# Optimization experiments

Hardware: AMD Instinct MI355X
Metric: run time of the kernel (lower is better)

## Reference

```python
"""Two layers of a hybrid autoregressive decoder (parallel head groups: GLA linear attention + multi-scale causal pooling mixer, dense SwiGLU FFN, pre-RMSNorm), run for a prompt group and a sample group with shared weights.

Inputs:
  x_prompt   (BATCH, SEQ, D_MODEL)        new sequences, positions 0..SEQ-1
  x_sample   (DEC_BATCH, DEC_SEQ, D_MODEL) new tokens at positions PAST_LEN..PAST_LEN+DEC_SEQ-1
  state_gla  (DEPTH, DEC_BATCH, GLA_HEADS, GLA_DK, GLA_DV)  GLA recurrent matrix state
  state_pool (DEPTH, DEC_BATCH, POOL_BUF, POOL_WIDTH)       last 15 pooling-input rows
  weights (leading DEPTH axis where per-layer)
Outputs (tuple):
  y_prompt          (BATCH, SEQ, D_MODEL)
  y_sample          (DEC_BATCH, DEC_SEQ, D_MODEL)
  state_gla_prompt  (DEPTH, BATCH, GLA_HEADS, GLA_DK, GLA_DV)
  state_pool_prompt (DEPTH, BATCH, POOL_BUF, POOL_WIDTH)
  state_gla_sample  (DEPTH, DEC_BATCH, GLA_HEADS, GLA_DK, GLA_DV)
  state_pool_sample (DEPTH, DEC_BATCH, POOL_BUF, POOL_WIDTH)
"""
import math
import jax
import jax.numpy as jnp
from jax import lax

D_MODEL = 2048
BATCH = 4
SEQ = 2048
DEPTH = 2
DEC_BATCH = 128
DEC_SEQ = 8
PAST_LEN = 16384

EPS = 1e-6
GLA_WIDTH = D_MODEL // 2
GLA_HEADS = 4
GLA_DV = GLA_WIDTH // GLA_HEADS
GLA_DK = GLA_DV // 2
GLA_LOWRANK = 16
GK_NORM = 16.0
GLA_CHUNK = 64
POOL_WIDTH = D_MODEL - GLA_WIDTH
POOL_WINDOWS = (2, 4, 8, 16)
POOL_GROUPS = 4
POOL_GC = POOL_WIDTH // POOL_GROUPS
POOL_BUF = 15
D_FF = ((8 * D_MODEL // 3 + 255) // 256) * 256
Q_END = GLA_HEADS * GLA_DK
K_END = Q_END + GLA_HEADS * GLA_DK
V_END = K_END + GLA_WIDTH
G_END = V_END + GLA_WIDTH
GK_END = G_END + GLA_LOWRANK
IN_WIDTH = GK_END + POOL_WIDTH


def rmsnorm(x, g):
    xf = x.astype(jnp.float32)
    r = lax.rsqrt(jnp.mean(xf * xf, axis=-1, keepdims=True) + EPS)
    return (xf * r).astype(x.dtype) * g


def gla(q, k, v, gk, s0):
    """Gated linear attention, per-token causal recurrence
    S_t = diag(a_t) S_{t-1} + k_t^T v_t ; o_t = q_t S_t, evaluated in chunks.
    q, k, gk: (B,T,H,DK); v: (B,T,H,DV); s0: (B,H,DK,DV). gk = log a_t."""
    B, T = q.shape[0], q.shape[1]
    c = math.gcd(T, GLA_CHUNK)
    n = T // c

    def split(a):
        return a.reshape(B, n, c, a.shape[2], a.shape[3]).transpose(1, 0, 3, 2, 4)

    qc, kc, vc, gc = split(q), split(k), split(v), split(gk)
    causal = jnp.tril(jnp.ones((c, c), dtype=bool))[:, :, None]

    def step(S, inp):
        qi, ki, vi, gi = inp
        b = jnp.cumsum(gi.astype(jnp.float32), axis=2)
        diff = b[:, :, :, None, :] - b[:, :, None, :, :]
        decay = jnp.exp(jnp.where(causal, diff, -jnp.inf))
        scores = jnp.einsum('bhid,bhjd,bhijd->bhij', qi.astype(jnp.float32), ki.astype(jnp.float32), decay)
        o_intra = jnp.einsum('bhij,bhjv->bhiv', scores, vi.astype(jnp.float32))
        o_inter = jnp.einsum('bhid,bhdv->bhiv', qi.astype(jnp.float32) * jnp.exp(b), S)
        b_last = b[:, :, -1:, :]
        k_dec = ki.astype(jnp.float32) * jnp.exp(b_last - b)
        S_new = jnp.exp(b_last[:, :, 0, :])[..., None] * S + jnp.einsum('bhjd,bhjv->bhdv', k_dec, vi.astype(jnp.float32))
        return S_new, o_intra + o_inter

    S_fin, o = lax.scan(step, s0.astype(jnp.float32), (qc, kc, vc, gc))
    o = o.transpose(1, 0, 3, 2, 4).reshape(B, T, GLA_HEADS, GLA_DV)
    return o.astype(q.dtype), S_fin.astype(s0.dtype)


def pool_mixer(u, buf, pos0, w_pool, pool_scale):
    """Multi-scale causal pooling: group i takes the trailing mean over POOL_WINDOWS[i]
    positions (cumulative-sum form, count clipped at the sequence start) minus the token,
    then a per-group linear map and per-channel scale. u: (B,T,POOL_WIDTH), buf: (B,POOL_BUF,POOL_WIDTH)."""
    B, T = u.shape[0], u.shape[1]
    ext = jnp.concatenate([buf.astype(u.dtype), u], axis=1)
    cs = jnp.cumsum(ext.astype(jnp.float32), axis=1)
    cs = jnp.pad(cs, ((0, 0), (1, 0), (0, 0)))
    pos = pos0 + jnp.arange(T)
    outs = []
    for i, w in enumerate(POOL_WINDOWS):
        lo, hi = i * POOL_GC, (i + 1) * POOL_GC
        s = cs[:, POOL_BUF + 1:POOL_BUF + 1 + T, lo:hi] - cs[:, POOL_BUF + 1 - w:POOL_BUF + 1 - w + T, lo:hi]
        cnt = jnp.minimum(w, pos + 1).astype(jnp.float32)[None, :, None]
        outs.append(s / cnt - u[..., lo:hi].astype(jnp.float32))
    d = jnp.stack(outs, axis=2).astype(u.dtype)
    y = jnp.einsum('btgc,gcd->btgd', d, w_pool).reshape(B, T, POOL_WIDTH) * pool_scale
    return y, ext[:, -POOL_BUF:]


def mixer(h, s_gla, buf, pos0, w_in, w_gk_up, b_gk, gla_norm, w_pool, pool_scale, w_out):
    B, T = h.shape[0], h.shape[1]
    proj = h @ w_in
    q = proj[..., :Q_END].reshape(B, T, GLA_HEADS, GLA_DK) * (GLA_DK ** -0.5)
    k = proj[..., Q_END:K_END].reshape(B, T, GLA_HEADS, GLA_DK)
    v = proj[..., K_END:V_END].reshape(B, T, GLA_HEADS, GLA_DV)
    g = proj[..., V_END:G_END]
    gk_lr = proj[..., G_END:GK_END]
    u = proj[..., GK_END:]
    gk = jax.nn.log_sigmoid((gk_lr @ w_gk_up + b_gk).astype(jnp.float32)) / GK_NORM
    gk = gk.reshape(B, T, GLA_HEADS, GLA_DK)
    o, s_new = gla(q, k, v, gk, s_gla)
    o = rmsnorm(o, gla_norm).reshape(B, T, GLA_WIDTH) * jax.nn.silu(g)
    p, buf_new = pool_mixer(u, buf, pos0, w_pool, pool_scale)
    out = jnp.concatenate([o, p.astype(o.dtype)], axis=-1) @ w_out
    return out, s_new, buf_new


def trunk(x, s_gla_all, buf_all, pos0, norm_mix, w_in, w_gk_up, b_gk, gla_norm, w_pool,
          pool_scale, w_out, norm_ffn, w_gate, w_up, w_down, norm_final):
    new_s, new_b = [], []
    for l in range(DEPTH):
        h = rmsnorm(x, norm_mix[l])
        m, s, b = mixer(h, s_gla_all[l], buf_all[l], pos0, w_in[l], w_gk_up[l], b_gk[l],
                        gla_norm[l], w_pool[l], pool_scale[l], w_out[l])
        x = x + m
        h = rmsnorm(x, norm_ffn[l])
        x = x + (jax.nn.silu(h @ w_gate[l]) * (h @ w_up[l])) @ w_down[l]
        new_s.append(s)
        new_b.append(b)
    return rmsnorm(x, norm_final), jnp.stack(new_s), jnp.stack(new_b)


def setup_inputs(seed: int = 0) -> dict:
    key = jax.random.key(seed)
    ks = jax.random.split(key, 20)
    f = jnp.float32
    nrm = lambda k, shape, s: jax.random.normal(k, shape, f) * s
    return {
        "x_prompt": nrm(ks[0], (BATCH, SEQ, D_MODEL), 1.0),
        "x_sample": nrm(ks[1], (DEC_BATCH, DEC_SEQ, D_MODEL), 1.0),
        "state_gla": nrm(ks[2], (DEPTH, DEC_BATCH, GLA_HEADS, GLA_DK, GLA_DV), 0.5),
        "state_pool": nrm(ks[3], (DEPTH, DEC_BATCH, POOL_BUF, POOL_WIDTH), 1.0),
        "norm_mix": 1.0 + nrm(ks[4], (DEPTH, D_MODEL), 0.01),
        "w_in": nrm(ks[5], (DEPTH, D_MODEL, IN_WIDTH), D_MODEL ** -0.5),
        "w_gk_up": nrm(ks[6], (DEPTH, GLA_LOWRANK, GLA_HEADS * GLA_DK), GLA_LOWRANK ** -0.5),
        "b_gk": nrm(ks[7], (DEPTH, GLA_HEADS * GLA_DK), 0.01),
        "gla_norm": 1.0 + nrm(ks[8], (DEPTH, GLA_DV), 0.01),
        "w_pool": nrm(ks[9], (DEPTH, POOL_GROUPS, POOL_GC, POOL_GC), POOL_GC ** -0.5),
        "pool_scale": 1.0 + nrm(ks[10], (DEPTH, POOL_WIDTH), 0.01),
        "w_out": nrm(ks[11], (DEPTH, D_MODEL, D_MODEL), D_MODEL ** -0.5),
        "norm_ffn": 1.0 + nrm(ks[12], (DEPTH, D_MODEL), 0.01),
        "w_gate": nrm(ks[13], (DEPTH, D_MODEL, D_FF), D_MODEL ** -0.5),
        "w_up": nrm(ks[14], (DEPTH, D_MODEL, D_FF), D_MODEL ** -0.5),
        "w_down": nrm(ks[15], (DEPTH, D_FF, D_MODEL), D_FF ** -0.5),
        "norm_final": 1.0 + nrm(ks[16], (D_MODEL,), 0.01),
    }


def reference(x_prompt, x_sample, state_gla, state_pool, norm_mix, w_in, w_gk_up, b_gk,
              gla_norm, w_pool, pool_scale, w_out, norm_ffn, w_gate, w_up, w_down, norm_final):
    s0_prompt = jnp.zeros((DEPTH, BATCH, GLA_HEADS, GLA_DK, GLA_DV), x_prompt.dtype)
    b0_prompt = jnp.zeros((DEPTH, BATCH, POOL_BUF, POOL_WIDTH), x_prompt.dtype)
    y_prompt, state_gla_prompt, state_pool_prompt = trunk(
        x_prompt, s0_prompt, b0_prompt, 0, norm_mix, w_in, w_gk_up, b_gk, gla_norm, w_pool,
        pool_scale, w_out, norm_ffn, w_gate, w_up, w_down, norm_final)
    y_sample, state_gla_sample, state_pool_sample = trunk(
        x_sample, state_gla, state_pool, PAST_LEN, norm_mix, w_in, w_gk_up, b_gk, gla_norm, w_pool,
        pool_scale, w_out, norm_ffn, w_gate, w_up, w_down, norm_final)
    return (y_prompt, y_sample, state_gla_prompt, state_pool_prompt, state_gla_sample, state_pool_sample)
```

## Files before the change

### kernel.hip

```cpp
#include <hip/hip_runtime.h>
#include <cstdio>
#include <cstdint>

#define LAS __attribute__((address_space(3)))
#define GAS __attribute__((address_space(1)))
typedef unsigned short bf16_t;
typedef short bf16x8 __attribute__((ext_vector_type(8)));
typedef float f32x4 __attribute__((ext_vector_type(4)));
typedef float f32x2 __attribute__((ext_vector_type(2)));
typedef unsigned u32x4 __attribute__((ext_vector_type(4)));
typedef unsigned u32x2 __attribute__((ext_vector_type(2)));
typedef __bf16 bf16x2_t __attribute__((ext_vector_type(2)));

constexpr int DM = 2048, NTOK = 9216, NPR = 8192, SEQ = 2048, DFF = 5632;
constexpr int INW = 4352, PLD = 4096;
constexpr int DK = 128, DV = 256, NCH = 32;
constexpr float EPS = 1e-6f;
constexpr int PC_Q = 0, PC_K = 512, PC_V = 1024, PC_G = 2048, PC_U = 3072;

constexpr size_t O_Y = 0, O_SGP = 18874368, O_SPP = 19922944, O_SGS = 20045824, O_SPS = 53600256, O_END = 57532416;

constexpr size_t MiB = 1u << 20;
constexpr size_t WS_CTL = 0, CTL_ZERO_BYTES = 1 * MiB;
constexpr size_t WS_SSP = 2 * MiB;
// ... 284 lines not shown
__device__ __forceinline__ void xcd_barrier(const XcdBarrier& b) {
    asm volatile("s_waitcnt vmcnt(0)" ::: "memory");
    __syncthreads();
    if (threadIdx.x == 0) {
        unsigned* bar = b.bar; unsigned bxid = b.x; asm volatile("" : "+s"(bar), "+s"(bxid));
        __builtin_amdgcn_s_waitcnt(0);
        unsigned nloc = b.st[0], nx = b.st[1];
        if (nloc == 0u) { xcd_barrier_complete(bar, bxid, nloc, nx); b.st[0] = nloc; b.st[1] = nx; }
        const unsigned old = xb_add(&bar[XB_XSUB(bxid)], 1u);
        const unsigned gen = old / nloc;
        if (old + 1u == (gen + 1u) * nloc) {
            __builtin_amdgcn_fence(__ATOMIC_RELEASE, "agent");
            asm volatile("s_waitcnt vmcnt(0)" ::: "memory");
            const unsigned og = xb_add(&bar[XB_TOP], 1u);
            const unsigned tg = og / nx;
            if (og + 1u == (tg + 1u) * nx) xb_add(&bar[XB_TOPGEN], 1u);
            else XB_SPIN(xb_ld(&bar[XB_TOPGEN]) == tg, bar);
            __builtin_amdgcn_fence(__ATOMIC_ACQUIRE, "agent");
            xb_add(&bar[XB_XGEN(bxid)], 1u);
            asm volatile("s_waitcnt vmcnt(0)" ::: "memory");
        } else {
            XB_SPIN(xb_ld(&bar[XB_XGEN(bxid)]) == gen, bar);
            __builtin_amdgcn_fence(__ATOMIC_ACQUIRE, "agent");
            asm volatile("s_waitcnt vmcnt(0)" ::: "memory");
        }
    }
    __syncthreads();
}

struct Args { const float* in[17]; float* out; unsigned char* ws; };
enum { I_XP = 0, I_XS, I_SG, I_SP, I_NMIX, I_WIN, I_WGK, I_BGK, I_GNORM, I_WPOOL, I_PSCALE, I_WOUT, I_NFFN, I_WGATE, I_WUP, I_WDOWN, I_NFIN };

__device__ __forceinline__ void transpose_item(const float* src, int ld, int nvalid, const float* kscale, float cscale, bf16_t* dst, int K, int k0, LAS float* scr, int lane) {
    const int c = lane & 31;
#pragma unroll 8
    for (int i = 0; i < 32; ++i) { const int kk = 2 * i + (lane >> 5); float v = 0.f;
        if (c < nvalid) { v = src[(size_t)(k0 + kk) * ld + c]; const float ks = kscale ? kscale[k0 + kk] : 1.f; v *= ks * cscale; }
        scr[kk * 33 + c] = v; }
    LDS_WAIT(); asm volatile("" ::: "memory");
    const int ch = lane & 7;
#pragma unroll
    for (int j = 0; j < 4; ++j) { const int n = (lane >> 3) + 8 * j; const LAS float* s = scr + (8 * ch) * 33 + n;
        u32x4 o; o.x = cvtpk(s[0 * 33], s[1 * 33]); o.y = cvtpk(s[2 * 33], s[3 * 33]); o.z = cvtpk(s[4 * 33], s[5 * 33]); o.w = cvtpk(s[6 * 33], s[7 * 33]);
        *(u32x4*)(dst + (size_t)n * K + k0 + 8 * ch) = o; }
    LDS_WAIT(); asm volatile("" ::: "memory");
}
constexpr int IT_IN = 32 * 136, IT_OUT = 32 * 64, IT_GU = 32 * 352, IT_DN = 88 * 64, IT_PL = 4 * 4 * 8, IT_LAYER = IT_IN + IT_OUT + IT_GU + IT_DN + IT_PL;
__device__ __forceinline__ void p0_prologue(const Args& a, LAS unsigned char* lds, int gw, int NGW, int wave) {
    const int lane = lane_id();
    LAS float* scr = (LAS float*)(lds + wave * 16384);
    for (int it = gw; it < 2 * IT_LAYER; it += NGW) {
        const int l = it / IT_LAYER; int r = it - l * IT_LAYER;
        unsigned char* wl = a.ws + WS_W + (size_t)l * W_LAYER;
        if (r < IT_IN) { const int kb = r / 136, nb = r - kb * 136, n0 = nb * 32;
            int sc, nv; if (n0 < 3072) { sc = n0; nv = 32; } else if (n0 < 4096) { sc = n0 + 16; nv = 32; } else if (n0 == 4096) { sc = 3072; nv = 16; } else { sc = 0; nv = 0; }
            transpose_item(a.in[I_WIN] + (size_t)l * DM * 4112 + sc, 4112, nv, a.in[I_NMIX] + l * DM, n0 < 512 ? 0.08838834764831845f : 1.f,
                           (bf16_t*)(wl + WO_IN) + (size_t)n0 * DM, DM, kb * 64, scr, lane); continue; } r -= IT_IN;
        if (r < IT_OUT) { const int kb = r / 64, nb = r - kb * 64, n0 = nb * 32;
            transpose_item(a.in[I_WOUT] + (size_t)l * DM * DM + n0, DM, 32, nullptr, 1.f, (bf16_t*)(wl + WO_OUT) + (size_t)n0 * DM, DM, kb * 64, scr, lane); continue; } r -= IT_OUT;
        if (r < IT_GU) { const int kb = r / 352, nb = r - kb * 352, n0 = nb * 32, t = n0 >> 8, rr = n0 & 255;
            const float* src = (rr < 128 ? a.in[I_WGATE] : a.in[I_WUP]) + (size_t)l * DM * DFF + 128 * t + (rr & 127);
            transpose_item(src, DFF, 32, a.in[I_NFFN] + l * DM, 1.f, (bf16_t*)(wl + WO_GU) + (size_t)n0 * DM, DM, kb * 64, scr, lane); continue; } r -= IT_GU;
        if (r < IT_DN) { const int kb = r / 64, nb = r - kb * 64, n0 = nb * 32;
            transpose_item(a.in[I_WDOWN] + (size_t)l * DFF * DM + n0, DM, 32, nullptr, 1.f, (bf16_t*)(wl + WO_DN) + (size_t)n0 * DFF, DFF, kb * 64, scr, lane); continue; } r -= IT_DN;
        { const int gi = r >> 5, q = r & 31, kb = q >> 3, nb = q & 7, n0 = nb * 32;
            transpose_item(a.in[I_WPOOL] + ((size_t)l * 4 + gi) * 65536 + n0, 256, 32, nullptr, 1.f, (bf16_t*)(wl + WO_PL) + (size_t)gi * 65536 + (size_t)n0 * 256, 256, kb * 64, scr, lane); }
    }
    bf16_t* xb = (bf16_t*)(a.ws + WS_XB); float* ssp = (float*)(a.ws + WS_SSP);
    for (int m = gw; m < NTOK; m += NGW) {
        const float* xr = (m < NPR) ? a.in[I_XP] + (size_t)m * DM : a.in[I_XS] + (size_t)(m - NPR) * DM;
        float ss = 0.f;
#pragma unroll
        for (int j = 0; j < 8; ++j) { const f32x4 v = ((const f32x4*)xr)[lane + 64 * j]; ss += (v.x * v.x + v.y * v.y) + (v.z * v.z + v.w * v.w);
            u32x2 w; w.x = cvtpk(v.x, v.y); w.y = cvtpk(v.z, v.w); ((u32x2*)(xb + (size_t)m * DM))[lane + 64 * j] = w; }
        ss = wave_sum(ss);
        if (lane < 32) ssp[(size_t)m * 32 + lane] = (lane == 0) ? ss : 0.f;
    }
}

__device__ __forceinline__ void gla_a_unit(const Args& a, int l, int unit, LAS unsigned char* lds, int wave) {
    const int lane = lane_id(), tid = wave * 64 + lane;
    const int bh = unit >> 5, c = unit & 31, b = bh >> 2, h = bh & 3, tok0 = b * SEQ + c * 64;
    const bf16_t* proj = (const bf16_t*)(a.ws + WS_PROJ); const float* gklr = (const float*)(a.ws + WS_GKLR);
    bf16_t* QT = (bf16_t*)(a.ws + WS_QT); bf16_t* KT = (bf16_t*)(a.ws + WS_KT); float* DEC = (float*)(a.ws + WS_DEC); float* UT = (float*)(a.ws + WS_UT);
    LAS float* Lgk = (LAS float*)(lds);
    LAS float* Lseg = (LAS float*)(lds + 4096);
    LAS bf16_t* Lkd = (LAS bf16_t*)(lds + 8192);
    LAS bf16_t* Lv = (LAS bf16_t*)(lds + 32768);
    if (tid < 256) ((LAS f32x4*)Lgk)[tid] = ((const f32x4*)(gklr + (size_t)tok0 * 16))[tid];
#pragma unroll
    for (int i = 0; i < 4; ++i) { const int p = tid + 512 * i, t = p >> 5, c16 = p & 31;
        const u32x4 v = *(const u32x4*)(proj + (size_t)(tok0 + t) * PLD + PC_V + h * DV + c16 * 8);
        LAS u32x2* d = (LAS u32x2*)(Lv + t * 260 + c16 * 8); d[0] = (u32x2){v.x, v.y}; d[1] = (u32x2){v.z, v.w}; }
    const int d = tid & 127, tq = tid >> 7;
    float w[16];
#pragma unroll
    for (int r = 0; r < 16; ++r) w[r] = a.in[I_WGK][(size_t)l * 16 * 512 + r * 512 + h * DK + d];
    const float bias = a.in[I_BGK][l * 512 + h * DK + d];
    unsigned short qv[16], kv[16];
#pragma unroll
    for (int i = 0; i < 16; ++i) { const size_t ro = (size_t)(tok0 + tq * 16 + i) * PLD + h * DK + d; qv[i] = proj[ro + PC_Q]; kv[i] = proj[ro + PC_K]; }
    __syncthreads();
    float bb[16]; float run = 0.f;
#pragma unroll
    for (int i = 0; i < 16; ++i) { const LAS f32x4* gp = (const LAS f32x4*)(Lgk + (tq * 16 + i) * 16); float x = bias;
#pragma unroll
        for (int r4 = 0; r4 < 4; ++r4) { const f32x4 g4 = gp[r4]; x += g4.x * w[4 * r4] + g4.y * w[4 * r4 + 1] + g4.z * w[4 * r4 + 2] + g4.w * w[4 * r4 + 3]; }
        run += logsig(x) * 0.0625f; bb[i] = run; }
    Lseg[tq * 128 + d] = run;
    __syncthreads();
    float off = 0.f, tot = 0.f;
#pragma unroll
    for (int q = 0; q < 4; ++q) { const float s = Lseg[q * 128 + d]; tot += s; if (q < tq) off += s; }
    unsigned kdp[8];
#pragma unroll
    for (int i = 0; i < 16; i += 2) { float kd2[2];
#pragma unroll
        for (int e = 0; e < 2; ++e) { const float bc = bb[i + e] + off, q = bf2f(qv[i + e]), k = bf2f(kv[i + e]);
            const size_t o = (size_t)(unit * 64 + tq * 16 + i + e) * DK + d;
            QT[o] = (bf16_t)(cvtpk(q * __expf(bc), 0.f) & 0xffffu); KT[o] = (bf16_t)(cvtpk(k * __expf(-bc), 0.f) & 0xffffu); kd2[e] = k * __expf(tot - bc); }
        kdp[i >> 1] = cvtpk(kd2[0], kd2[1]); }
    { LAS u32x4* kp = (LAS u32x4*)(Lkd + d * 72 + tq * 16); kp[0] = (u32x4){kdp[0], kdp[1], kdp[2], kdp[3]}; kp[1] = (u32x4){kdp[4], kdp[5], kdp[6], kdp[7]}; }
    if (tq == 0) DEC[(size_t)unit * DK + d] = __expf(tot);
    __syncthreads();
    const int dv0 = wave * 32, lr = lane & 15, lq = lane >> 4;
    bf16x8 vf[2][2];
#pragma unroll
    for (int mt = 0; mt < 2; ++mt)
#pragma unroll
        for (int ks = 0; ks < 2; ++ks)
#pragma unroll
            for (int j = 0; j < 8; ++j) vf[mt][ks][j] = (short)Lv[(ks * 32 + 8 * lq + j) * 260 + dv0 + mt * 16 + lr];
#pragma unroll
    for (int nt = 0; nt < 8; ++nt) {
        bf16x8 kf[2];
#pragma unroll
        for (int ks = 0; ks < 2; ++ks) kf[ks] = *(const LAS bf16x8*)(Lkd + (nt * 16 + lr) * 72 + ks * 32 + 8 * lq);
#pragma unroll
        for (int mt = 0; mt < 2; ++mt) { f32x4 acc = {0.f, 0.f, 0.f, 0.f};
#pragma unroll
            for (int ks = 0; ks < 2; ++ks) acc = __builtin_amdgcn_mfma_f32_16x16x32_bf16(kf[ks], vf[mt][ks], acc, 0, 0, 0);
            *(f32x4*)(UT + ((size_t)unit * DV + dv0 + mt * 16 + lr) * DK + nt * 16 + lq * 4) = acc; }
    }
    __syncthreads();
}

__device__ __forceinline__ void gla_sample_unit(const Args& a, int l, int unit, LAS unsigned char* lds, int wave) {
    const int lane = lane_id(), tid = wave * 64 + lane;
    const int b = unit >> 2, h = unit & 3, row0 = NPR + b * 8;
    const bf16_t* proj = (const bf16_t*)(a.ws + WS_PROJ); const float* gklr = (const float*)(a.ws + WS_GKLR); bf16_t* A2 = (bf16_t*)(a.ws + WS_A2);
    LAS float* Lgk = (LAS float*)(lds);
    LAS float* Lqt = (LAS float*)(lds + 1024);
    LAS float* Lkt = (LAS float*)(lds + 5120);
    LAS float* Lkd = (LAS float*)(lds + 9216);
    LAS float* Ldec = (LAS float*)(lds + 13312);
    LAS float* Lsc = (LAS float*)(lds + 13824);
    LAS float* Lo = (LAS float*)(lds + 16384);
    LAS float* Lv = (LAS float*)(lds + 81920);
    if (tid < 32) ((LAS f32x4*)Lgk)[tid] = ((const f32x4*)(gklr + (size_t)row0 * 16))[tid];
    __syncthreads();
    if (tid < 128) {
        const int d = tid; float w[16];
#pragma unroll
        for (int r = 0; r < 16; ++r) w[r] = a.in[I_WGK][(size_t)l * 16 * 512 + r * 512 + h * DK + d];
        const float bias = a.in[I_BGK][l * 512 + h * DK + d];
        float bb[8]; float run = 0.f;
#pragma unroll
        for (int t = 0; t < 8; ++t) { float x = bias;
#pragma unroll
            for (int r = 0; r < 16; ++r) x += Lgk[t * 16 + r] * w[r];
            run += logsig(x) * 0.0625f; bb[t] = run; }
#pragma unroll
        for (int t = 0; t < 8; ++t) { const size_t ro = (size_t)(row0 + t) * PLD + h * DK + d; const float q = bf2f(proj[ro + PC_Q]), k = bf2f(proj[ro + PC_K]);
            Lqt[d * 8 + t] = q * __expf(bb[t]); Lkt[t * 128 + d] = k * __expf(-bb[t]); Lkd[d * 8 + t] = k * __expf(run - bb[t]); }
        Ldec[d] = __expf(run);
    }
    __syncthreads();
    if (tid < 64) { const int i = tid >> 3, j = tid & 7; float s = 0.f;
        if (j <= i) for (int d = 0; d < 128; ++d) s += Lqt[d * 8 + i] * Lkt[j * 128 + d];
        Lsc[i * 8 + j] = s; }
    const int dv4 = lane * 4;
    f32x4 v[8];
#pragma unroll
    for (int t = 0; t < 8; ++t) { const u32x2 p = *(const u32x2*)(proj + (size_t)(row0 + t) * PLD + PC_V + h * DV + dv4); v[t] = (f32x4){bflo(p.x), bfhi(p.x), bflo(p.y), bfhi(p.y)}; }
    if (wave == 0) {
#pragma unroll
        for (int t = 0; t < 8; ++t) *(LAS f32x4*)(Lv + t * 256 + dv4) = v[t]; }
    const float* s0p = a.in[I_SG] + ((((size_t)l * 128 + b) * 4 + h) * DK) * DV;
    float* snp = a.out + O_SGS + ((((size_t)l * 128 + b) * 4 + h) * DK) * DV;
    f32x4 op[8];
#pragma unroll
    for (int t = 0; t < 8; ++t) op[t] = (f32x4){0.f, 0.f, 0.f, 0.f};
#pragma unroll 4
    for (int i = 0; i < 16; ++i) { const int dk = wave * 16 + i;
        const f32x4 s0 = *(const f32x4*)(s0p + (size_t)dk * DV + dv4);
        const f32x4 qa = *(const LAS f32x4*)(Lqt + dk * 8), qb = *(const LAS f32x4*)(Lqt + dk * 8 + 4);
        const f32x4 ka = *(const LAS f32x4*)(Lkd + dk * 8), kb = *(const LAS f32x4*)(Lkd + dk * 8 + 4);
        f32x4 sn = s0 * Ldec[dk];
        op[0] += qa.x * s0; op[1] += qa.y * s0; op[2] += qa.z * s0; op[3] += qa.w * s0; op[4] += qb.x * s0; op[5] += qb.y * s0; op[6] += qb.z * s0; op[7] += qb.w * s0;
        sn += ka.x * v[0]; sn += ka.y * v[1]; sn += ka.z * v[2]; sn += ka.w * v[3]; sn += kb.x * v[4]; sn += kb.y * v[5]; sn += kb.z * v[6]; sn += kb.w * v[7];
        *(f32x4*)(snp + (size_t)dk * DV + dv4) = sn; }
#pragma unroll
    for (int t = 0; t < 8; ++t) *(LAS f32x4*)(Lo + (wave * 8 + t) * 256 + dv4) = op[t];
    __syncthreads();
    { const int t = wave; f32x4 o = {0.f, 0.f, 0.f, 0.f};
#pragma unroll
        for (int w8 = 0; w8 < 8; ++w8) o += *(const LAS f32x4*)(Lo + (w8 * 8 + t) * 256 + dv4);
        for (int j = 0; j <= t; ++j) o += Lsc[t * 8 + j] * *(const LAS f32x4*)(Lv + j * 256 + dv4);
        float ss = (o.x * o.x + o.y * o.y) + (o.z * o.z + o.w * o.w); ss = wave_sum(ss);
        const float r = rsqrtf(ss * (1.0f / DV) + EPS);
        const u32x2 gp = *(const u32x2*)(proj + (size_t)(row0 + t) * PLD + PC_G + h * DV + dv4);
        const f32x4 gn = *(const f32x4*)(a.in[I_GNORM] + l * DV + dv4);
        const float o0 = o.x * r * gn.x * silu_f(bflo(gp.x)), o1 = o.y * r * gn.y * silu_f(bfhi(gp.x)), o2 = o.z * r * gn.z * silu_f(bflo(gp.y)), o3 = o.w * r * gn.w * silu_f(bfhi(gp.y));
        u32x2 w; w.x = cvtpk(o0, o1); w.y = cvtpk(o2, o3); *(u32x2*)(A2 + (size_t)(row0 + t) * DM + h * DV + dv4) = w; }
    __syncthreads();
}

__device__ __forceinline__ void pool_d_phase(const Args& a, int l, int NT, int bx, int wave) {
    const int gtid = bx * 512 + wave * 64 + lane_id();
    const bf16_t* proj = (const bf16_t*)(a.ws + WS_PROJ); bf16_t* DP = (bf16_t*)(a.ws + WS_DP);
    const float* spool = a.in[I_SP] + (size_t)l * 128 * 15 * 1024;
    for (int idx = gtid; idx < NTOK * 128; idx += NT) {
        const int tok = idx >> 7, rem = idx & 127, gi = rem >> 5, c8 = rem & 31, ch = gi * 256 + c8 * 8, w = 2 << gi;
        float s[8];
#pragma unroll
        for (int e = 0; e < 8; ++e) s[e] = 0.f;
        float ut[8]; float cnt;
        if (tok < NPR) { const int t = tok & (SEQ - 1); const int lo = (t - w + 1) > 0 ? (t - w + 1) : 0; cnt = (float)(t - lo + 1);
            for (int tau = lo; tau <= t; ++tau) { const u32x4 p = *(const u32x4*)(proj + (size_t)(tok - t + tau) * PLD + PC_U + ch);
                ut[0] = bflo(p.x); ut[1] = bfhi(p.x); ut[2] = bflo(p.y); ut[3] = bfhi(p.y); ut[4] = bflo(p.z); ut[5] = bfhi(p.z); ut[6] = bflo(p.w); ut[7] = bfhi(p.w);
#pragma unroll
                for (int e = 0; e < 8; ++e) s[e] += ut[e]; }
        } else { const int bs = (tok - NPR) >> 3, t = tok & 7; cnt = (float)w;
            for (int tau = t - w + 1; tau <= t; ++tau) {
                if (tau >= 0) { const u32x4 p = *(const u32x4*)(proj + (size_t)(tok - t + tau) * PLD + PC_U + ch);
                    ut[0] = bflo(p.x); ut[1] = bfhi(p.x); ut[2] = bflo(p.y); ut[3] = bfhi(p.y); ut[4] = bflo(p.z); ut[5] = bfhi(p.z); ut[6] = bflo(p.w); ut[7] = bfhi(p.w);
                } else { const float* bp = spool + ((size_t)bs * 15 + 15 + tau) * 1024 + ch; const f32x4 x0 = *(const f32x4*)bp, x1 = *(const f32x4*)(bp + 4);
                    ut[0] = x0.x; ut[1] = x0.y; ut[2] = x0.z; ut[3] = x0.w; ut[4] = x1.x; ut[5] = x1.y; ut[6] = x1.z; ut[7] = x1.w; }
#pragma unroll
                for (int e = 0; e < 8; ++e) s[e] += ut[e]; }
        }
        const float ic = 1.0f / cnt; u32x4 o;
        o.x = cvtpk(s[0] * ic - ut[0], s[1] * ic - ut[1]); o.y = cvtpk(s[2] * ic - ut[2], s[3] * ic - ut[3]); o.z = cvtpk(s[4] * ic - ut[4], s[5] * ic - ut[5]); o.w = cvtpk(s[6] * ic - ut[6], s[7] * ic - ut[7]);
        *(u32x4*)(DP + ((size_t)gi * NTOK + tok) * 256 + c8 * 8) = o;
    }
    float* spp = a.out + O_SPP + (size_t)l * 4 * 15 * 1024; float* sps = a.out + O_SPS + (size_t)l * 128 * 15 * 1024;
    for (int idx = gtid; idx < (4 + 128) * 15 * 128; idx += NT) {
        const int c8 = idx & 127, rj = idx >> 7, ch = c8 * 8;
        if (rj < 60) { const int bq = rj / 15, j = rj - bq * 15;
            const u32x4 p = *(const u32x4*)(proj + (size_t)(bq * SEQ + SEQ - 15 + j) * PLD + PC_U + ch); float* o = spp + ((size_t)bq * 15 + j) * 1024 + ch;
            *(f32x4*)o = (f32x4){bflo(p.x), bfhi(p.x), bflo(p.y), bfhi(p.y)}; *(f32x4*)(o + 4) = (f32x4){bflo(p.z), bfhi(p.z), bflo(p.w), bfhi(p.w)};
        } else { const int r2 = rj - 60, bs = r2 / 15, j = r2 - bs * 15; float* o = sps + ((size_t)bs * 15 + j) * 1024 + ch;
            if (j < 7) { const float* bp = spool + ((size_t)bs * 15 + 8 + j) * 1024 + ch; *(f32x4*)o = *(const f32x4*)bp; *(f32x4*)(o + 4) = *(const f32x4*)(bp + 4); }
            else { const u32x4 p = *(const u32x4*)(proj + (size_t)(NPR + bs * 8 + j - 7) * PLD + PC_U + ch);
                *(f32x4*)o = (f32x4){bflo(p.x), bfhi(p.x), bflo(p.y), bfhi(p.y)}; *(f32x4*)(o + 4) = (f32x4){bflo(p.z), bfhi(p.z), bflo(p.w), bfhi(p.w)}; } }
    }
}

__device__ __forceinline__ void gla_scan_phase(const Args& a, int l, int NT, int bx, int wave) {
    const int gtid = bx * 512 + wave * 64 + lane_id();
    const float* UT = (const float*)(a.ws + WS_UT); const float* DEC = (const float*)(a.ws + WS_DEC); bf16_t* ST = (bf16_t*)(a.ws + WS_ST);
    float* sgp = a.out + O_SGP + (size_t)l * 16 * DK * DV;
    for (int g = gtid; g < 16 * DV * 32; g += NT) {
        const int bh = g >> 13, dv = (g >> 5) & 255, dk4 = (g & 31) * 4;
        f32x4 s = {0.f, 0.f, 0.f, 0.f};
#pragma unroll 8
        for (int c = 0; c < NCH; ++c) { const size_t o = ((size_t)(bh * NCH + c) * DV + dv) * DK + dk4;
            const f32x4 u = *(const f32x4*)(UT + o); const f32x4 dc = *(const f32x4*)(DEC + (size_t)(bh * NCH + c) * DK + dk4);
            u32x2 w; w.x = cvtpk(s.x, s.y); w.y = cvtpk(s.z, s.w); *(u32x2*)(ST + o) = w;
            s = dc * s + u; }
        float* op = sgp + ((size_t)bh * DK + dk4) * DV + dv; op[0] = s.x; op[DV] = s.y; op[2 * DV] = s.z; op[3 * DV] = s.w;
    }
}

__device__ __forceinline__ void gla_c_unit(const Args& a, int l, int unit, LAS unsigned char* lds, int wave) {
    const int lane = lane_id(), tid = wave * 64 + lane;
    const int bh = unit >> 5, c = unit & 31, b = bh >> 2, h = bh & 3, tok0 = b * SEQ + c * 64;
    const bf16_t* proj = (const bf16_t*)(a.ws + WS_PROJ); const bf16_t* QT = (const bf16_t*)(a.ws + WS_QT); const bf16_t* KT = (const bf16_t*)(a.ws + WS_KT);
    const bf16_t* ST = (const bf16_t*)(a.ws + WS_ST); bf16_t* A2 = (bf16_t*)(a.ws + WS_A2);
    LAS bf16_t* Lq = (LAS bf16_t*)(lds);
    LAS bf16_t* Lk = (LAS bf16_t*)(lds + 17408);
    LAS bf16_t* Lp = (LAS bf16_t*)(lds + 34816);
    LAS bf16_t* Lv = (LAS bf16_t*)(lds + 45056);
    LAS float* Lss = (LAS float*)(lds + 78336);
    const int lr = lane & 15, lq = lane >> 4, dv0 = wave * 32;
    bf16x8 sf[2][4];
#pragma unroll
    for (int nd = 0; nd < 2; ++nd)
#pragma unroll
        for (int ks = 0; ks < 4; ++ks) sf[nd][ks] = *(const bf16x8*)(ST + ((size_t)unit * DV + dv0 + nd * 16 + lr) * DK + ks * 32 + 8 * lq);
#pragma unroll
    for (int i = 0; i < 2; ++i) { const int p = tid + 512 * i, row = p >> 4, c16 = p & 15;
        *(LAS u32x4*)(Lq + row * 136 + c16 * 8) = *(const u32x4*)(QT + (size_t)(unit * 64 + row) * DK + c16 * 8);
        *(LAS u32x4*)(Lk + row * 136 + c16 * 8) = *(const u32x4*)(KT + (size_t)(unit * 64 + row) * DK + c16 * 8); }
#pragma unroll
    for (int i = 0; i < 4; ++i) { const int p = tid + 512 * i, t = p >> 5, c16 = p & 31;
        const u32x4 v = *(const u32x4*)(proj + (size_t)(tok0 + t) * PLD + PC_V + h * DV + c16 * 8);
        LAS u32x2* d = (LAS u32x2*)(Lv + t * 260 + c16 * 8); d[0] = (u32x2){v.x, v.y}; d[1] = (u32x2){v.z, v.w}; }
    __syncthreads();
    { const int mi = wave >> 1;
#pragma unroll
// ... 33 lines not shown
    for (int mi = 0; mi < 4; ++mi) { float ss = 0.f;
#pragma unroll
        for (int nd = 0; nd < 2; ++nd) { const f32x4 x = o[mi][nd]; ss += (x.x * x.x + x.y * x.y) + (x.z * x.z + x.w * x.w); }
        ss = xor16_sum(ss); ss = xor32_sum(ss);
        if (lq == 0) Lss[(mi * 16 + lr) * 8 + wave] = ss; }
    __syncthreads();
#pragma unroll
    for (int mi = 0; mi < 4; ++mi) { const int t = mi * 16 + lr; const f32x4 s0 = *(const LAS f32x4*)(Lss + t * 8), s1 = *(const LAS f32x4*)(Lss + t * 8 + 4);
        const float r = rsqrtf((((s0.x + s0.y) + (s0.z + s0.w)) + ((s1.x + s1.y) + (s1.z + s1.w))) * (1.0f / DV) + EPS);
#pragma unroll
        for (int nd = 0; nd < 2; ++nd) { const int dvg = dv0 + nd * 16 + lq * 4;
            const u32x2 gp = *(const u32x2*)(proj + (size_t)(tok0 + t) * PLD + PC_G + h * DV + dvg);
            const f32x4 gn = *(const f32x4*)(a.in[I_GNORM] + l * DV + dvg); const f32x4 x = o[mi][nd];
            const float o0 = x.x * r * gn.x * silu_f(bflo(gp.x)), o1 = x.y * r * gn.y * silu_f(bfhi(gp.x)), o2 = x.z * r * gn.z * silu_f(bflo(gp.y)), o3 = x.w * r * gn.w * silu_f(bfhi(gp.y));
            u32x2 w; w.x = cvtpk(o0, o1); w.y = cvtpk(o2, o3); *(u32x2*)(A2 + (size_t)(tok0 + t) * DM + h * DV + dvg) = w; } }
    __syncthreads();
}

__device__ __forceinline__ void final_norm_phase(const Args& a, int gw, int NGW) {
    const int lane = lane_id();
    float* X = a.out + O_Y; const float* ssp = (const float*)(a.ws + WS_SSP); const float* gn = a.in[I_NFIN];
    for (int m = gw; m < NTOK; m += NGW) {
        float ss = (lane < 32) ? ssp[(size_t)m * 32 + lane] : 0.f; ss = wave_sum(ss);
        const float r = rsqrtf(ss * (1.0f / DM) + EPS);
#pragma unroll
        for (int j = 0; j < 8; ++j) { f32x4* p = (f32x4*)(X + (size_t)m * DM) + lane + 64 * j; const f32x4 g4 = ((const f32x4*)gn)[lane + 64 * j]; const f32x4 v = *p; *p = (v * r) * g4; }
    }
}

#ifndef PM
#define PM 0xFFFF
#endif
#define PH(b) if constexpr ((PM >> (b)) & 1)
__global__ void __launch_bounds__(512, 2) fwd_megakernel(Args args) {
    extern __shared__ __attribute__((aligned(16))) unsigned char lds_raw[];
    LAS unsigned char* lds = (LAS unsigned char*)lds_raw;
    volatile LAS unsigned* MISC = (volatile LAS unsigned*)(lds + MISC_OFF);
    const int tid = threadIdx.x, wave0 = __builtin_amdgcn_readfirstlane(tid >> 6);
    const int G = gridDim.x, bx = blockIdx.x;
    for (int u = tid; u < (LDS_BYTES - LDSCTL_OFF) / 4; u += 512) ((LAS unsigned*)(lds + LDSCTL_OFF))[u] = 0u;
    __syncthreads();
    XcdBarrier bar = xcd_barrier_post((unsigned*)(args.ws + WS_CTL) + CW_BAR, MISC + 8);
#define OPQ() int G_ = G, bx_ = bx, wave = wave0; unsigned char* ws = args.ws; asm volatile("" : "+s"(G_), "+s"(bx_), "+s"(ws), "+s"(wave))

    PH(0) p0_prologue(args, lds, bx * 8 + wave0, G * 8, wave0);
    xcd_barrier(bar);
#pragma unroll 1
    for (int l = 0; l < 2; ++l) {
        PH(1) {
            OPQ(); unsigned char* wl = ws + WS_W + (size_t)l * W_LAYER;
            pg8::Gemm g{(const bf16_t*)(ws + WS_XB), (const bf16_t*)(wl + WO_IN)}; pg8::StaticOrder S; S.init(NTOK, INW, G_, bx_);
            pg8::EpiInProj E{(bf16_t*)(ws + WS_PROJ), (float*)(ws + WS_GKLR), (const float*)(ws + WS_SSP)};
            pg8::gemm_phase<pg8::EpiInProj, pg8::StaticOrder, DM, DM, DM, 0>(lds, g, S, E, wave);
        }
        xcd_barrier(bar);
        {
            OPQ();
            PH(2) for (int u = bx_; u < 512; u += G_) gla_sample_unit(args, l, u, lds, wave);
            PH(3) for (int u = bx_; u < 512; u += G_) gla_a_unit(args, l, u, lds, wave);
            PH(4) pool_d_phase(args, l, G_ * 512, bx_, wave);
        }
        xcd_barrier(bar);
        {
            OPQ(); unsigned char* wl = ws + WS_W + (size_t)l * W_LAYER;
            PH(5) gla_scan_phase(args, l, G_ * 512, bx_, wave);
            __syncthreads();
            PH(6) {
            pg8::Gemm g{(const bf16_t*)(ws + WS_DP), (const bf16_t*)(wl + WO_PL)}; pg8::PoolOrder S{G_, bx_};
            pg8::EpiPool E{(bf16_t*)(ws + WS_A2), args.in[I_PSCALE] + l * 1024};
            pg8::gemm_phase<pg8::EpiPool, pg8::PoolOrder, 256, 256, 256, 131072>(lds, g, S, E, wave); }
        }
        xcd_barrier(bar);
        {
            OPQ();
            PH(7) for (int u = bx_; u < 512; u += G_) gla_c_unit(args, l, u, lds, wave);
        }
        xcd_barrier(bar);
        PH(8) {
            OPQ(); unsigned char* wl = ws + WS_W + (size_t)l * W_LAYER; float* X = args.out + O_Y;
            pg8::Gemm g{(const bf16_t*)(ws + WS_A2), (const bf16_t*)(wl + WO_OUT)}; pg8::StaticOrder S; S.init(NTOK, DM, G_, bx_);
            pg8::EpiResid E{l == 0 ? args.in[I_XP] : X, l == 0 ? args.in[I_XS] - (size_t)NPR * DM : X, X, (bf16_t*)(ws + WS_XB), (float*)(ws + WS_SSP)};
            pg8::gemm_phase<pg8::EpiResid, pg8::StaticOrder, DM, DM, DM, 0>(lds, g, S, E, wave);
        }
        xcd_barrier(bar);
        PH(9) {
            OPQ(); unsigned char* wl = ws + WS_W + (size_t)l * W_LAYER;
            pg8::Gemm g{(const bf16_t*)(ws + WS_XB), (const bf16_t*)(wl + WO_GU)}; pg8::StaticOrder S; S.init(NTOK, 2 * DFF, G_, bx_);
            pg8::EpiGateUp E{(bf16_t*)(ws + WS_ACT), (const float*)(ws + WS_SSP)};
            pg8::gemm_phase<pg8::EpiGateUp, pg8::StaticOrder, DM, DM, DM, 0>(lds, g, S, E, wave);
        }
        xcd_barrier(bar);
        PH(10) {
            OPQ(); unsigned char* wl = ws + WS_W + (size_t)l * W_LAYER; float* X = args.out + O_Y;
            pg8::Gemm g{(const bf16_t*)(ws + WS_ACT), (const bf16_t*)(wl + WO_DN)}; pg8::StaticOrder S; S.init(NTOK, DM, G_, bx_);
            pg8::EpiResid E{X, X, X, (bf16_t*)(ws + WS_XB), (float*)(ws + WS_SSP)};
            pg8::gemm_phase<pg8::EpiResid, pg8::StaticOrder, DFF, DFF, DFF, 0>(lds, g, S, E, wave);
        }
        xcd_barrier(bar);
    }
    PH(11) { OPQ(); final_norm_phase(args, bx_ * 8 + wave, G_ * 8); }
}

extern "C" void kernel_launch(void* const* d_in, const int* in_sizes, int n_in, void* d_out, int out_size, void* d_ws, size_t ws_size, hipStream_t stream) {
    static int grid = 0;
    if (grid == 0) {
        if (n_in != 17 || out_size != (int)O_END || ws_size < WS_END) { fprintf(stderr, "kernel_launch: unexpected shapes: n_in %d out %d ws %zu\n", n_in, out_size, ws_size); grid = -1; return; }
        int dev = 0, cus = 0;
        if (hipGetDevice(&dev) != hipSuccess || hipDeviceGetAttribute(&cus, hipDeviceAttributeMultiprocessorCount, dev) != hipSuccess) { grid = -1; return; }
        if (hipFuncSetAttribute((const void*)fwd_megakernel, hipFuncAttributeMaxDynamicSharedMemorySize, LDS_BYTES) != hipSuccess) { fprintf(stderr, "kernel_launch: hipFuncSetAttribute failed\n"); grid = -1; return; }
        int per_cu = 0;
        if (hipOccupancyMaxActiveBlocksPerMultiprocessor(&per_cu, (const void*)fwd_megakernel, 512, LDS_BYTES) != hipSuccess || per_cu < 1) fprintf(stderr, "kernel_launch: occupancy query reports %d\n", per_cu);
        (void)hipGetLastError();
        grid = cus;
    }
    if (grid < 0) return;
    if (hipMemsetAsync((char*)d_ws + WS_CTL, 0, CTL_ZERO_BYTES, stream) != hipSuccess) return;
    Args a{};
    for (int i = 0; i < 17; ++i) a.in[i] = (const float*)d_in[i];
    a.out = (float*)d_out; a.ws = (unsigned char*)d_ws;
    hipLaunchKernelGGL(fwd_megakernel, dim3(grid), dim3(512), LDS_BYTES, stream, a);
}
```

Measured before the change: 2.685 ms.

## Batch weight-transpose loads, store GLA intra-chunk states in bf16, specialize pooling by window

Several independent changes. The weight-transpose prologue now issues all 32 global loads up front and applies the row scale after the LDS transpose. The GLA chunk-state buffer UT is stored as bf16 instead of fp32, which halves its traffic between the chunk phase and the scan. The sample path preloads its initial state into registers. Pooling differences are computed per window size with templated, fully unrolled loops instead of data-dependent loops. The bf16 UT lowers precision of the scan inputs, and added DUP/REP macros for duplicating phases are timing-probe scaffolding that is disabled by default.

```diff
diff --git a/kernel.hip b/kernel.hip
--- a/kernel.hip
+++ b/kernel.hip
@@ -340,16 +340,25 @@
 enum { I_XP = 0, I_XS, I_SG, I_SP, I_NMIX, I_WIN, I_WGK, I_BGK, I_GNORM, I_WPOOL, I_PSCALE, I_WOUT, I_NFFN, I_WGATE, I_WUP, I_WDOWN, I_NFIN };
 
 __device__ __forceinline__ void transpose_item(const float* src, int ld, int nvalid, const float* kscale, float cscale, bf16_t* dst, int K, int k0, LAS float* scr, int lane) {
-    const int c = lane & 31;
-#pragma unroll 8
-    for (int i = 0; i < 32; ++i) { const int kk = 2 * i + (lane >> 5); float v = 0.f;
-        if (c < nvalid) { v = src[(size_t)(k0 + kk) * ld + c]; const float ks = kscale ? kscale[k0 + kk] : 1.f; v *= ks * cscale; }
-        scr[kk * 33 + c] = v; }
+    const int c = lane & 31, cc = c < nvalid ? c : 0; const float msk = c < nvalid ? 1.f : 0.f;
+    float v[32];
+    if (nvalid > 0) {
+        const float* sp = src + (size_t)(k0 + (lane >> 5)) * ld + cc;
+#pragma unroll
+        for (int i = 0; i < 32; ++i) v[i] = sp[(size_t)(2 * i) * ld];
+    } else {
+#pragma unroll
+        for (int i = 0; i < 32; ++i) v[i] = 0.f;
+    }
+    const int ch = lane & 7;
+    f32x4 ks0 = {cscale, cscale, cscale, cscale}, ks1 = ks0;
+    if (kscale) { ks0 = *(const f32x4*)(kscale + k0 + 8 * ch) * cscale; ks1 = *(const f32x4*)(kscale + k0 + 8 * ch + 4) * cscale; }
+#pragma unroll
+    for (int i = 0; i < 32; ++i) scr[(2 * i + (lane >> 5)) * 33 + c] = v[i] * msk;
     LDS_WAIT(); asm volatile("" ::: "memory");
-    const int ch = lane & 7;
 #pragma unroll
     for (int j = 0; j < 4; ++j) { const int n = (lane >> 3) + 8 * j; const LAS float* s = scr + (8 * ch) * 33 + n;
-        u32x4 o; o.x = cvtpk(s[0 * 33], s[1 * 33]); o.y = cvtpk(s[2 * 33], s[3 * 33]); o.z = cvtpk(s[4 * 33], s[5 * 33]); o.w = cvtpk(s[6 * 33], s[7 * 33]);
+        u32x4 o; o.x = cvtpk(s[0 * 33] * ks0.x, s[1 * 33] * ks0.y); o.y = cvtpk(s[2 * 33] * ks0.z, s[3 * 33] * ks0.w); o.z = cvtpk(s[4 * 33] * ks1.x, s[5 * 33] * ks1.y); o.w = cvtpk(s[6 * 33] * ks1.z, s[7 * 33] * ks1.w);
         *(u32x4*)(dst + (size_t)n * K + k0 + 8 * ch) = o; }
     LDS_WAIT(); asm volatile("" ::: "memory");
 }
@@ -390,7 +399,7 @@
     const int lane = lane_id(), tid = wave * 64 + lane;
     const int bh = unit >> 5, c = unit & 31, b = bh >> 2, h = bh & 3, tok0 = b * SEQ + c * 64;
     const bf16_t* proj = (const bf16_t*)(a.ws + WS_PROJ); const float* gklr = (const float*)(a.ws + WS_GKLR);
-    bf16_t* QT = (bf16_t*)(a.ws + WS_QT); bf16_t* KT = (bf16_t*)(a.ws + WS_KT); float* DEC = (float*)(a.ws + WS_DEC); float* UT = (float*)(a.ws + WS_UT);
+    bf16_t* QT = (bf16_t*)(a.ws + WS_QT); bf16_t* KT = (bf16_t*)(a.ws + WS_KT); float* DEC = (float*)(a.ws + WS_DEC); bf16_t* UT = (bf16_t*)(a.ws + WS_UT);
     LAS float* Lgk = (LAS float*)(lds);
     LAS float* Lseg = (LAS float*)(lds + 4096);
     LAS bf16_t* Lkd = (LAS bf16_t*)(lds + 8192);
@@ -448,7 +457,7 @@
         for (int mt = 0; mt < 2; ++mt) { f32x4 acc = {0.f, 0.f, 0.f, 0.f};
 #pragma unroll
             for (int ks = 0; ks < 2; ++ks) acc = __builtin_amdgcn_mfma_f32_16x16x32_bf16(kf[ks], vf[mt][ks], acc, 0, 0, 0);
-            *(f32x4*)(UT + ((size_t)unit * DV + dv0 + mt * 16 + lr) * DK + nt * 16 + lq * 4) = acc; }
+            u32x2 w2; w2.x = cvtpk(acc[0], acc[1]); w2.y = cvtpk(acc[2], acc[3]); *(u32x2*)(UT + ((size_t)unit * DV + dv0 + mt * 16 + lr) * DK + nt * 16 + lq * 4) = w2; }
     }
     __syncthreads();
 }
@@ -499,9 +508,12 @@
     f32x4 op[8];
 #pragma unroll
     for (int t = 0; t < 8; ++t) op[t] = (f32x4){0.f, 0.f, 0.f, 0.f};
-#pragma unroll 4
+    f32x4 s0v[16];
+#pragma unroll
+    for (int i = 0; i < 16; ++i) s0v[i] = *(const f32x4*)(s0p + (size_t)(wave * 16 + i) * DV + dv4);
+#pragma unroll
     for (int i = 0; i < 16; ++i) { const int dk = wave * 16 + i;
-        const f32x4 s0 = *(const f32x4*)(s0p + (size_t)dk * DV + dv4);
+        const f32x4 s0 = s0v[i];
         const f32x4 qa = *(const LAS f32x4*)(Lqt + dk * 8), qb = *(const LAS f32x4*)(Lqt + dk * 8 + 4);
         const f32x4 ka = *(const LAS f32x4*)(Lkd + dk * 8), kb = *(const LAS f32x4*)(Lkd + dk * 8 + 4);
         f32x4 sn = s0 * Ldec[dk];
@@ -524,34 +536,44 @@
     __syncthreads();
 }
 
+template <int W> __device__ __forceinline__ void pool_d_items(const bf16_t* proj, const float* spool, bf16_t* DP, int gi, int i0, int i1, int NT) {
+    for (int idx = i0; idx < i1; idx += NT) {
+        const int tok = idx >> 5, c8 = idx & 31, ch = gi * 256 + c8 * 8;
+        u32x4 p[W]; f32x4 e0[W], e1[W]; float wt[W];
+        if (tok < NPR) { const int t = tok & (SEQ - 1);
+#pragma unroll
+            for (int j = 0; j < W; ++j) { const int tau = t - j; wt[j] = tau >= 0 ? 1.f : 0.f; p[j] = *(const u32x4*)(proj + (size_t)(tok - (tau >= 0 ? j : 0)) * PLD + PC_U + ch); }
+            float s[8];
+#pragma unroll
+            for (int e = 0; e < 8; ++e) s[e] = 0.f;
+#pragma unroll
+            for (int j = 0; j < W; ++j) { s[0] += wt[j] * bflo(p[j].x); s[1] += wt[j] * bfhi(p[j].x); s[2] += wt[j] * bflo(p[j].y); s[3] += wt[j] * bfhi(p[j].y); s[4] += wt[j] * bflo(p[j].z); s[5] += wt[j] * bfhi(p[j].z); s[6] += wt[j] * bflo(p[j].w); s[7] += wt[j] * bfhi(p[j].w); }
+            const float ic = 1.0f / (float)((t + 1) < W ? (t + 1) : W); u32x4 o;
+            o.x = cvtpk(s[0] * ic - bflo(p[0].x), s[1] * ic - bfhi(p[0].x)); o.y = cvtpk(s[2] * ic - bflo(p[0].y), s[3] * ic - bfhi(p[0].y));
+            o.z = cvtpk(s[4] * ic - bflo(p[0].z), s[5] * ic - bfhi(p[0].z)); o.w = cvtpk(s[6] * ic - bflo(p[0].w), s[7] * ic - bfhi(p[0].w));
+            *(u32x4*)(DP + ((size_t)gi * NTOK + tok) * 256 + c8 * 8) = o;
+        } else { const int bs = (tok - NPR) >> 3, t = tok & 7;
+#pragma unroll
+            for (int j = 0; j < W; ++j) { const int tau = t - j;
+                if (tau >= 0) { const u32x4 q = *(const u32x4*)(proj + (size_t)(tok - j) * PLD + PC_U + ch); e0[j] = (f32x4){bflo(q.x), bfhi(q.x), bflo(q.y), bfhi(q.y)}; e1[j] = (f32x4){bflo(q.z), bfhi(q.z), bflo(q.w), bfhi(q.w)}; }
+                else { const float* bp = spool + ((size_t)bs * 15 + 15 + tau) * 1024 + ch; e0[j] = *(const f32x4*)bp; e1[j] = *(const f32x4*)(bp + 4); } }
+            f32x4 s0 = e0[0], s1 = e1[0];
+#pragma unroll
+            for (int j = 1; j < W; ++j) { s0 += e0[j]; s1 += e1[j]; }
+            const float ic = 1.0f / (float)W; s0 = s0 * ic - e0[0]; s1 = s1 * ic - e1[0]; u32x4 o;
+            o.x = cvtpk(s0.x, s0.y); o.y = cvtpk(s0.z, s0.w); o.z = cvtpk(s1.x, s1.y); o.w = cvtpk(s1.z, s1.w);
+            *(u32x4*)(DP + ((size_t)gi * NTOK + tok) * 256 + c8 * 8) = o;
+        }
+    }
+}
 __device__ __forceinline__ void pool_d_phase(const Args& a, int l, int NT, int bx, int wave) {
     const int gtid = bx * 512 + wave * 64 + lane_id();
     const bf16_t* proj = (const bf16_t*)(a.ws + WS_PROJ); bf16_t* DP = (bf16_t*)(a.ws + WS_DP);
     const float* spool = a.in[I_SP] + (size_t)l * 128 * 15 * 1024;
-    for (int idx = gtid; idx < NTOK * 128; idx += NT) {
-        const int tok = idx >> 7, rem = idx & 127, gi = rem >> 5, c8 = rem & 31, ch = gi * 256 + c8 * 8, w = 2 << gi;
-        float s[8];
-#pragma unroll
-        for (int e = 0; e < 8; ++e) s[e] = 0.f;
-        float ut[8]; float cnt;
-        if (tok < NPR) { const int t = tok & (SEQ - 1); const int lo = (t - w + 1) > 0 ? (t - w + 1) : 0; cnt = (float)(t - lo + 1);
-            for (int tau = lo; tau <= t; ++tau) { const u32x4 p = *(const u32x4*)(proj + (size_t)(tok - t + tau) * PLD + PC_U + ch);
-                ut[0] = bflo(p.x); ut[1] = bfhi(p.x); ut[2] = bflo(p.y); ut[3] = bfhi(p.y); ut[4] = bflo(p.z); ut[5] = bfhi(p.z); ut[6] = bflo(p.w); ut[7] = bfhi(p.w);
-#pragma unroll
-                for (int e = 0; e < 8; ++e) s[e] += ut[e]; }
-        } else { const int bs = (tok - NPR) >> 3, t = tok & 7; cnt = (float)w;
-            for (int tau = t - w + 1; tau <= t; ++tau) {
-                if (tau >= 0) { const u32x4 p = *(const u32x4*)(proj + (size_t)(tok - t + tau) * PLD + PC_U + ch);
-                    ut[0] = bflo(p.x); ut[1] = bfhi(p.x); ut[2] = bflo(p.y); ut[3] = bfhi(p.y); ut[4] = bflo(p.z); ut[5] = bfhi(p.z); ut[6] = bflo(p.w); ut[7] = bfhi(p.w);
-                } else { const float* bp = spool + ((size_t)bs * 15 + 15 + tau) * 1024 + ch; const f32x4 x0 = *(const f32x4*)bp, x1 = *(const f32x4*)(bp + 4);
-                    ut[0] = x0.x; ut[1] = x0.y; ut[2] = x0.z; ut[3] = x0.w; ut[4] = x1.x; ut[5] = x1.y; ut[6] = x1.z; ut[7] = x1.w; }
-#pragma unroll
-                for (int e = 0; e < 8; ++e) s[e] += ut[e]; }
-        }
-        const float ic = 1.0f / cnt; u32x4 o;
-        o.x = cvtpk(s[0] * ic - ut[0], s[1] * ic - ut[1]); o.y = cvtpk(s[2] * ic - ut[2], s[3] * ic - ut[3]); o.z = cvtpk(s[4] * ic - ut[4], s[5] * ic - ut[5]); o.w = cvtpk(s[6] * ic - ut[6], s[7] * ic - ut[7]);
-        *(u32x4*)(DP + ((size_t)gi * NTOK + tok) * 256 + c8 * 8) = o;
-    }
+    pool_d_items<2>(proj, spool, DP, 0, gtid, NTOK * 32, NT);
+    pool_d_items<4>(proj, spool, DP, 1, gtid, NTOK * 32, NT);
+    pool_d_items<8>(proj, spool, DP, 2, gtid, NTOK * 32, NT);
+    pool_d_items<16>(proj, spool, DP, 3, gtid, NTOK * 32, NT);
     float* spp = a.out + O_SPP + (size_t)l * 4 * 15 * 1024; float* sps = a.out + O_SPS + (size_t)l * 128 * 15 * 1024;
     for (int idx = gtid; idx < (4 + 128) * 15 * 128; idx += NT) {
         const int c8 = idx & 127, rj = idx >> 7, ch = c8 * 8;
@@ -567,14 +589,14 @@
 
 __device__ __forceinline__ void gla_scan_phase(const Args& a, int l, int NT, int bx, int wave) {
     const int gtid = bx * 512 + wave * 64 + lane_id();
-    const float* UT = (const float*)(a.ws + WS_UT); const float* DEC = (const float*)(a.ws + WS_DEC); bf16_t* ST = (bf16_t*)(a.ws + WS_ST);
+    const bf16_t* UT = (const bf16_t*)(a.ws + WS_UT); const float* DEC = (const float*)(a.ws + WS_DEC); bf16_t* ST = (bf16_t*)(a.ws + WS_ST);
     float* sgp = a.out + O_SGP + (size_t)l * 16 * DK * DV;
     for (int g = gtid; g < 16 * DV * 32; g += NT) {
         const int bh = g >> 13, dv = (g >> 5) & 255, dk4 = (g & 31) * 4;
         f32x4 s = {0.f, 0.f, 0.f, 0.f};
 #pragma unroll 8
         for (int c = 0; c < NCH; ++c) { const size_t o = ((size_t)(bh * NCH + c) * DV + dv) * DK + dk4;
-            const f32x4 u = *(const f32x4*)(UT + o); const f32x4 dc = *(const f32x4*)(DEC + (size_t)(bh * NCH + c) * DK + dk4);
+            const u32x2 uw = *(const u32x2*)(UT + o); const f32x4 u = {bflo(uw.x), bfhi(uw.x), bflo(uw.y), bfhi(uw.y)}; const f32x4 dc = *(const f32x4*)(DEC + (size_t)(bh * NCH + c) * DK + dk4);
             u32x2 w; w.x = cvtpk(s.x, s.y); w.y = cvtpk(s.z, s.w); *(u32x2*)(ST + o) = w;
             s = dc * s + u; }
         float* op = sgp + ((size_t)bh * DK + dk4) * DV + dv; op[0] = s.x; op[DV] = s.y; op[2 * DV] = s.z; op[3 * DV] = s.w;
@@ -674,6 +696,10 @@
 #define PM 0xFFFF
 #endif
 #define PH(b) if constexpr ((PM >> (b)) & 1)
+#ifndef DUP
+#define DUP 0
+#endif
+#define REP(b) for (int rep_ = 0; rep_ < (((DUP >> (b)) & 1) ? 2 : 1); ++rep_)
 __global__ void __launch_bounds__(512, 2) fwd_megakernel(Args args) {
     extern __shared__ __attribute__((aligned(16))) unsigned char lds_raw[];
     LAS unsigned char* lds = (LAS unsigned char*)lds_raw;
@@ -685,11 +711,11 @@
     XcdBarrier bar = xcd_barrier_post((unsigned*)(args.ws + WS_CTL) + CW_BAR, MISC + 8);
 #define OPQ() int G_ = G, bx_ = bx, wave = wave0; unsigned char* ws = args.ws; asm volatile("" : "+s"(G_), "+s"(bx_), "+s"(ws), "+s"(wave))
 
-    PH(0) p0_prologue(args, lds, bx * 8 + wave0, G * 8, wave0);
+    REP(0) PH(0) p0_prologue(args, lds, bx * 8 + wave0, G * 8, wave0);
     xcd_barrier(bar);
 #pragma unroll 1
     for (int l = 0; l < 2; ++l) {
-        PH(1) {
+        REP(1) PH(1) {
             OPQ(); unsigned char* wl = ws + WS_W + (size_t)l * W_LAYER;
             pg8::Gemm g{(const bf16_t*)(ws + WS_XB), (const bf16_t*)(wl + WO_IN)}; pg8::StaticOrder S; S.init(NTOK, INW, G_, bx_);
             pg8::EpiInProj E{(bf16_t*)(ws + WS_PROJ), (float*)(ws + WS_GKLR), (const float*)(ws + WS_SSP)};
@@ -698,16 +724,16 @@
         xcd_barrier(bar);
         {
             OPQ();
-            PH(2) for (int u = bx_; u < 512; u += G_) gla_sample_unit(args, l, u, lds, wave);
-            PH(3) for (int u = bx_; u < 512; u += G_) gla_a_unit(args, l, u, lds, wave);
-            PH(4) pool_d_phase(args, l, G_ * 512, bx_, wave);
+            REP(2) PH(2) for (int u = bx_; u < 512; u += G_) gla_sample_unit(args, l, u, lds, wave);
+            REP(3) PH(3) for (int u = bx_; u < 512; u += G_) gla_a_unit(args, l, u, lds, wave);
+            REP(4) PH(4) pool_d_phase(args, l, G_ * 512, bx_, wave);
         }
         xcd_barrier(bar);
         {
             OPQ(); unsigned char* wl = ws + WS_W + (size_t)l * W_LAYER;
-            PH(5) gla_scan_phase(args, l, G_ * 512, bx_, wave);
+            REP(5) PH(5) gla_scan_phase(args, l, G_ * 512, bx_, wave);
             __syncthreads();
-            PH(6) {
+            REP(6) PH(6) {
             pg8::Gemm g{(const bf16_t*)(ws + WS_DP), (const bf16_t*)(wl + WO_PL)}; pg8::PoolOrder S{G_, bx_};
             pg8::EpiPool E{(bf16_t*)(ws + WS_A2), args.in[I_PSCALE] + l * 1024};
             pg8::gemm_phase<pg8::EpiPool, pg8::PoolOrder, 256, 256, 256, 131072>(lds, g, S, E, wave); }
@@ -715,7 +741,7 @@
         xcd_barrier(bar);
         {
             OPQ();
-            PH(7) for (int u = bx_; u < 512; u += G_) gla_c_unit(args, l, u, lds, wave);
+            REP(7) PH(7) for (int u = bx_; u < 512; u += G_) gla_c_unit(args, l, u, lds, wave);
         }
         xcd_barrier(bar);
         PH(8) {
@@ -725,7 +751,7 @@
             pg8::gemm_phase<pg8::EpiResid, pg8::StaticOrder, DM, DM, DM, 0>(lds, g, S, E, wave);
         }
         xcd_barrier(bar);
-        PH(9) {
+        REP(9) PH(9) {
             OPQ(); unsigned char* wl = ws + WS_W + (size_t)l * W_LAYER;
             pg8::Gemm g{(const bf16_t*)(ws + WS_XB), (const bf16_t*)(wl + WO_GU)}; pg8::StaticOrder S; S.init(NTOK, 2 * DFF, G_, bx_);
             pg8::EpiGateUp E{(bf16_t*)(ws + WS_ACT), (const float*)(ws + WS_SSP)};
@@ -739,6 +765,7 @@
             pg8::gemm_phase<pg8::EpiResid, pg8::StaticOrder, DFF, DFF, DFF, 0>(lds, g, S, E, wave);
         }
         xcd_barrier(bar);
+        REP(12) xcd_barrier(bar);
     }
     PH(11) { OPQ(); final_norm_phase(args, bx_ * 8 + wave, G_ * 8); }
 }
```

Result: faster. 2.447 ms (-8.9%).
